# Performance work log

Measured on AMD Instinct MI355X. Metric: run time of the kernel, lower is better.

## Reference

```python
"""Hybrid decoder trunk: DEPTH layers of a parallel-branch (Griffin-style gated merge) residual block.

Each layer computes:
  h = RMSNorm(x)
  z = h @ W_in  (one combined projection; columns split among SSM input, short-conv B/C/x,
                 attention q/k/v and three D_MODEL-wide branch gates)
  branch A: S5-style complex-diagonal SSM (32 groups x 16 channels, 64-dim complex state per group,
            ZOH discretisation, associative scan), y = Re(C s) + D u, GELU, GLU
  branch B: short gated convolution  y = B * causal_dwconv3(C * x)
  branch C: sliding-window (128) grouped-query attention with per-head sinks and a T5 relative
            position bias table shared by all layers, computed over banded 128-blocks
  merge:    m = sum_r sigmoid(gate_r) * (branch_r @ W_branch[r]);  x += m @ W_out
  x += SwiGLU(RMSNorm(x))
  x += sigmoid(RMSNorm(x) @ W_pg) * (p[i] @ W_pp)      (per-layer input embedding)
Final RMSNorm.

Inputs: x (BATCH, SEQ, D_MODEL), p (DEPTH, BATCH, SEQ, 256), parameters stacked over DEPTH.
Output: (BATCH, SEQ, D_MODEL).
"""
import math
import jax, jax.numpy as jnp
from jax import lax

D_MODEL = 1024
BATCH = 4
SEQ = 8192
DEPTH = 4

PLE_DIM = 256
BRANCH_WIDTH = 512
N_BRANCH = 3
SSM_WIDTH = BRANCH_WIDTH
SSM_GROUP = 16
SSM_GROUPS = SSM_WIDTH // SSM_GROUP
SSM_STATE = 64
DT_MIN = 1e-3
DT_MAX = 1e-1
CONV_WIDTH = BRANCH_WIDTH
CONV_TAPS = 3
HEAD_DIM = 64
N_Q_HEADS = BRANCH_WIDTH // HEAD_DIM
N_KV_HEADS = 2
GQA_GROUP = N_Q_HEADS // N_KV_HEADS
ATTN_WIDTH = N_Q_HEADS * HEAD_DIM
KV_WIDTH = N_KV_HEADS * HEAD_DIM
WINDOW = 128
BLOCK = WINDOW
ATTN_SCALE = 1.0 / math.sqrt(HEAD_DIM)
REL_BUCKETS = 32
REL_MAX_DIST = 128
FFN_HIDDEN = -(-8 * D_MODEL // (3 * 256)) * 256
RMS_EPS = 1e-6

IN_SIZES = (SSM_WIDTH, CONV_WIDTH, CONV_WIDTH, CONV_WIDTH, ATTN_WIDTH, KV_WIDTH, KV_WIDTH, N_BRANCH * D_MODEL)
IN_WIDTH = SSM_WIDTH + 3 * CONV_WIDTH + ATTN_WIDTH + 2 * KV_WIDTH + N_BRANCH * D_MODEL


def rms_norm(x, g):
    xf = x.astype(jnp.float32)
    y = xf * lax.rsqrt(jnp.mean(xf * xf, axis=-1, keepdims=True) + RMS_EPS)
    return (y * g.astype(jnp.float32)).astype(x.dtype)


def split_columns(z):
    offs, acc = [], 0
    for s in IN_SIZES[:-1]:
        acc += s
        offs.append(acc)
    return jnp.split(z, offs, axis=-1)


def t5_bucket(dist):
    exact = REL_BUCKETS // 2
    df = jnp.maximum(dist, 1).astype(jnp.float32)
    large = exact + (jnp.log(df / exact) / math.log(REL_MAX_DIST / exact) * (REL_BUCKETS - exact)).astype(jnp.int32)
    large = jnp.minimum(large, REL_BUCKETS - 1)
    return jnp.where(dist < exact, dist, large)


def band_bias_and_mask(rel_table, n_blocks):
    qi = jnp.arange(BLOCK)[:, None]
    kj = jnp.arange(2 * BLOCK)[None, :]
    dist = qi + BLOCK - kj
    band = (dist >= 0) & (dist < WINDOW)
    bucket = t5_bucket(jnp.clip(dist, 0, REL_MAX_DIST - 1))
    bias = jnp.transpose(rel_table[bucket], (2, 0, 1)).astype(jnp.float32)
    blk = jnp.arange(n_blocks)[:, None, None]
    valid = band[None] & ((blk > 0) | (kj[None] >= BLOCK))
    return bias, valid


def s5_ssm(u, lam_re, lam_im, b_re, b_im, c_re, c_im, d_skip, log_dt, w_glu):
    bsz, seq, _ = u.shape
    ug = u.reshape(bsz, seq, SSM_GROUPS, SSM_GROUP)
    dt = jnp.exp(log_dt)[:, None]
    mag = jnp.exp(lam_re * dt)
    ang = lam_im * dt
    a_re = mag * jnp.cos(ang)
    a_im = mag * jnp.sin(ang)
    den = lam_re * lam_re + lam_im * lam_im
    nr = a_re - 1.0
    coef_re = (nr * lam_re + a_im * lam_im) / den
    coef_im = (a_im * lam_re - nr * lam_im) / den
    bb_re = coef_re[..., None] * b_re - coef_im[..., None] * b_im
    bb_im = coef_re[..., None] * b_im + coef_im[..., None] * b_re
    bu_re = jnp.einsum('bsgp,gnp->bsgn', ug, bb_re)
    bu_im = jnp.einsum('bsgp,gnp->bsgn', ug, bb_im)
    a_re_t = jnp.broadcast_to(a_re[None, None], (1, seq, SSM_GROUPS, SSM_STATE))
    a_im_t = jnp.broadcast_to(a_im[None, None], (1, seq, SSM_GROUPS, SSM_STATE))

    def combine(left, right):
        a1r, a1i, b1r, b1i = left
        a2r, a2i, b2r, b2i = right
        return (a2r * a1r - a2i * a1i,
                a2r * a1i + a2i * a1r,
                a2r * b1r - a2i * b1i + b2r,
                a2r * b1i + a2i * b1r + b2i)

    _, _, h_re, h_im = lax.associative_scan(combine, (a_re_t, a_im_t, bu_re, bu_im), axis=1)
    y = jnp.einsum('gpn,bsgn->bsgp', c_re, h_re) - jnp.einsum('gpn,bsgn->bsgp', c_im, h_im)
    y = y.reshape(bsz, seq, SSM_WIDTH) + d_skip * u
    y = jax.nn.gelu(y)
    return y * jax.nn.sigmoid(y @ w_glu)


def short_conv(b_gate, c_gate, xc, conv_w):
    v = c_gate * xc
    vp = jnp.pad(v, ((0, 0), (CONV_TAPS - 1, 0), (0, 0)))
    seq = v.shape[1]
    y = conv_w[0] * vp[:, 0:seq] + conv_w[1] * vp[:, 1:seq + 1] + conv_w[2] * vp[:, 2:seq + 2]
    return b_gate * y


def swa_attention(q, k, v, sinks, bias, valid):
    bsz, seq, _ = q.shape
    nb = seq // BLOCK
    qb = q.reshape(bsz, nb, BLOCK, N_KV_HEADS, GQA_GROUP, HEAD_DIM)

    def with_prev(t):
        tb = t.reshape(bsz, nb, BLOCK, N_KV_HEADS, HEAD_DIM)
        prev = jnp.pad(tb, ((0, 0), (1, 0), (0, 0), (0, 0), (0, 0)))[:, :-1]
        return jnp.concatenate([prev, tb], axis=2)

    kb = with_prev(k)
    vb = with_prev(v)
    s = jnp.einsum('bnqhgd,bnkhd->bnhgqk', qb, kb).astype(jnp.float32) * ATTN_SCALE
    s = s + bias.reshape(N_KV_HEADS, GQA_GROUP, BLOCK, 2 * BLOCK)
    s = jnp.where(valid[None, :, None, None], s, -jnp.inf)
    sink = sinks.astype(jnp.float32).reshape(N_KV_HEADS, GQA_GROUP)[None, None, :, :, None, None]
    m = jnp.maximum(jnp.max(s, axis=-1, keepdims=True), sink)
    pexp = jnp.exp(s - m)
    w = pexp / (jnp.sum(pexp, axis=-1, keepdims=True) + jnp.exp(sink - m))
    o = jnp.einsum('bnhgqk,bnkhd->bnqhgd', w.astype(v.dtype), vb)
    return o.reshape(bsz, seq, ATTN_WIDTH)


def setup_inputs(seed: int = 0) -> dict:
    key = jax.random.key(seed)
    ks = jax.random.split(key, 26)
    f32 = jnp.float32

    def nrm(k, shape, scale):
        return jax.random.normal(k, shape, f32) * scale

    n_idx = jnp.arange(SSM_STATE, dtype=f32)
    log_dt = jax.random.uniform(ks[10], (DEPTH, SSM_GROUPS), f32, math.log(DT_MIN), math.log(DT_MAX))
    return {
        "x": nrm(ks[0], (BATCH, SEQ, D_MODEL), 1.0),
        "p": nrm(ks[1], (DEPTH, BATCH, SEQ, PLE_DIM), 1.0),
        "rel_bias": nrm(ks[2], (REL_BUCKETS, N_Q_HEADS), 0.1),
        "norm_mix": 1.0 + nrm(ks[3], (DEPTH, D_MODEL), 0.02),
        "w_in": nrm(ks[4], (DEPTH, D_MODEL, IN_WIDTH), D_MODEL ** -0.5),
        "ssm_lambda_re": -0.5 + nrm(ks[5], (DEPTH, SSM_GROUPS, SSM_STATE), 0.01),
        "ssm_lambda_im": jnp.pi * n_idx + nrm(ks[6], (DEPTH, SSM_GROUPS, SSM_STATE), 0.01),
        "ssm_b_re": nrm(ks[7], (DEPTH, SSM_GROUPS, SSM_STATE, SSM_GROUP), (2 * SSM_GROUP) ** -0.5),
        "ssm_b_im": nrm(ks[8], (DEPTH, SSM_GROUPS, SSM_STATE, SSM_GROUP), (2 * SSM_GROUP) ** -0.5),
        "ssm_c_re": nrm(ks[9], (DEPTH, SSM_GROUPS, SSM_GROUP, SSM_STATE), SSM_STATE ** -0.5),
        "ssm_c_im": nrm(ks[11], (DEPTH, SSM_GROUPS, SSM_GROUP, SSM_STATE), SSM_STATE ** -0.5),
        "ssm_d": nrm(ks[12], (DEPTH, SSM_WIDTH), 1.0),
        "ssm_log_dt": log_dt,
        "ssm_w_glu": nrm(ks[13], (DEPTH, SSM_WIDTH, SSM_WIDTH), SSM_WIDTH ** -0.5),
        "conv_w": nrm(ks[14], (DEPTH, CONV_TAPS, CONV_WIDTH), CONV_TAPS ** -0.5),
        "attn_sinks": nrm(ks[15], (DEPTH, N_Q_HEADS), 0.5),
        "w_branch": nrm(ks[16], (DEPTH, N_BRANCH, BRANCH_WIDTH, D_MODEL), BRANCH_WIDTH ** -0.5),
        "w_out": nrm(ks[17], (DEPTH, D_MODEL, D_MODEL), D_MODEL ** -0.5),
        "norm_ffn": 1.0 + nrm(ks[18], (DEPTH, D_MODEL), 0.02),
        "w_ffn_in": nrm(ks[19], (DEPTH, D_MODEL, 2 * FFN_HIDDEN), D_MODEL ** -0.5),
        "w_ffn_out": nrm(ks[20], (DEPTH, FFN_HIDDEN, D_MODEL), FFN_HIDDEN ** -0.5),
        "norm_ple": 1.0 + nrm(ks[21], (DEPTH, D_MODEL), 0.02),
        "w_ple_gate": nrm(ks[22], (DEPTH, D_MODEL, D_MODEL), D_MODEL ** -0.5),
        "w_ple_proj": nrm(ks[23], (DEPTH, PLE_DIM, D_MODEL), PLE_DIM ** -0.5),
        "norm_final": 1.0 + nrm(ks[24], (D_MODEL,), 0.02),
    }


def reference(x, p, rel_bias, norm_mix, w_in, ssm_lambda_re, ssm_lambda_im, ssm_b_re, ssm_b_im,
              ssm_c_re, ssm_c_im, ssm_d, ssm_log_dt, ssm_w_glu, conv_w, attn_sinks, w_branch, w_out,
              norm_ffn, w_ffn_in, w_ffn_out, norm_ple, w_ple_gate, w_ple_proj, norm_final):
    seq = x.shape[1]
    bias, valid = band_bias_and_mask(rel_bias, seq // BLOCK)
    for i in range(DEPTH):
        h = rms_norm(x, norm_mix[i])
        z = h @ w_in[i]
        u, cb, cc, cx, q, k, v, gates = split_columns(z)
        y_ssm = s5_ssm(u, ssm_lambda_re[i], ssm_lambda_im[i], ssm_b_re[i], ssm_b_im[i],
                       ssm_c_re[i], ssm_c_im[i], ssm_d[i], ssm_log_dt[i], ssm_w_glu[i])
        y_conv = short_conv(cb, cc, cx, conv_w[i])
        y_attn = swa_attention(q, k, v, attn_sinks[i], bias, valid)
        g = jax.nn.sigmoid(gates)
        merged = (g[..., 0:D_MODEL] * (y_ssm @ w_branch[i, 0])
                  + g[..., D_MODEL:2 * D_MODEL] * (y_conv @ w_branch[i, 1])
                  + g[..., 2 * D_MODEL:3 * D_MODEL] * (y_attn @ w_branch[i, 2]))
        x = x + merged @ w_out[i]
        hf = rms_norm(x, norm_ffn[i]) @ w_ffn_in[i]
        x = x + (jax.nn.silu(hf[..., :FFN_HIDDEN]) * hf[..., FFN_HIDDEN:]) @ w_ffn_out[i]
        pg = jax.nn.sigmoid(rms_norm(x, norm_ple[i]) @ w_ple_gate[i])
        x = x + pg * (p[i] @ w_ple_proj[i])
    return rms_norm(x, norm_final)
```

## Files before the change

### kernel.hip

```cpp
#include <hip/hip_runtime.h>
#include <hip/hip_cooperative_groups.h>
#include <cstdio>
namespace cg = cooperative_groups;

#define LAS __attribute__((address_space(3)))
typedef unsigned short bf16_t;
typedef short bf16x8 __attribute__((ext_vector_type(8)));
typedef float f32x4 __attribute__((ext_vector_type(4)));
typedef unsigned u32x4 __attribute__((ext_vector_type(4)));
typedef unsigned u32x2 __attribute__((ext_vector_type(2)));

#ifndef N_LAYERS
#define N_LAYERS 4
#endif

constexpr int T_TOK = 32768, SEQ = 8192, DM = 1024, ZW = 2816, INW = 5888, FFH = 2816;
constexpr int LCH = 32;
constexpr size_t MiB = 1048576;
constexpr size_t OFF_WB = 0, WB_BYTES = 36 * MiB, OFF_PB = 72 * MiB, PB_BYTES = 16 * MiB, OFF_XB0 = 104 * MiB, OFF_SSQ = 168 * MiB, SSQ_BYTES = 2 * MiB,
                 OFF_ZB = 174 * MiB, OFF_YI = 350 * MiB, OFF_MG = 382 * MiB, OFF_TG = 446 * MiB, OFF_MO = 470 * MiB, OFF_S = 478 * MiB, OFF_H = 494 * MiB,
                 OFF_VT = 510 * MiB, OFF_KT = 518 * MiB, OFF_AL = 522 * MiB, OFF_BIAS = 522 * MiB + 65536, OFF_GT = 523 * MiB, OFF_BAR = 528 * MiB;
constexpr size_t W_IN = 0, W_G = 2883584, W_GLU = 6029312, W_BR = 6291456, W_OUT = 7864320, W_FFI = 8912896, W_FFO = 14680064, W_PG = 17563648, W_PP = 18612224;

struct Params {
    const float *x, *p, *rel_bias, *norm_mix, *w_in, *lam_re, *lam_im, *b_re, *b_im, *c_re, *c_im, *ssm_d, *log_dt, *w_glu, *conv_w, *sinks, *w_branch, *w_out,
        *norm_ffn, *w_ffn_in, *w_ffn_out, *norm_ple, *w_ple_gate, *w_ple_proj, *norm_final;
    float* out; unsigned char* ws;
};

__device__ __forceinline__ int ltid() { int t = threadIdx.x; asm volatile("" : "+v"(t)); return t; }
__device__ __forceinline__ unsigned cvt_pk_bf16(float lo, float hi) { unsigned r; asm volatile("v_cvt_pk_bf16_f32 %0, %1, %2" : "=v"(r) : "v"(lo), "v"(hi)); return r; }
__device__ __forceinline__ float bf_lo(unsigned w) { return __uint_as_float(w << 16); }
__device__ __forceinline__ float bf_hi(unsigned w) { return __uint_as_float(w & 0xffff0000u); }
__device__ __forceinline__ float sigmoidf_(float v) { return __builtin_amdgcn_rcpf(1.0f + __expf(-v)); }
__device__ __forceinline__ float gelu_tanh(float y) { const float z = 1.5957691216057308f * (y + 0.044715f * y * y * y); return y * sigmoidf_(z); }
__device__ __forceinline__ u32x4 pack8(const f32x4 a, const f32x4 b) { u32x4 w; w.x = cvt_pk_bf16(a[0], a[1]); w.y = cvt_pk_bf16(a[2], a[3]); w.z = cvt_pk_bf16(b[0], b[1]); w.w = cvt_pk_bf16(b[2], b[3]); return w; }
__device__ __forceinline__ void unpack8(const u32x4 w, f32x4& a, f32x4& b) { a[0] = bf_lo(w.x); a[1] = bf_hi(w.x); a[2] = bf_lo(w.y); a[3] = bf_hi(w.y); b[0] = bf_lo(w.z); b[1] = bf_hi(w.z); b[2] = bf_lo(w.w); b[3] = bf_hi(w.w); }
__device__ __forceinline__ unsigned pack4_u8(const f32x4 v) { const unsigned q0 = (unsigned)(v[0] * 255.0f + 0.5f), q1 = (unsigned)(v[1] * 255.0f + 0.5f), q2 = (unsigned)(v[2] * 255.0f + 0.5f), q3 = (unsigned)(v[3] * 255.0f + 0.5f);
    return q0 | (q1 << 8) | (q2 << 16) | (q3 << 24); }
__device__ __forceinline__ unsigned pack4_u8c(const f32x4 v) { const unsigned q0 = (unsigned)fmaxf(v[0] * 255.0f + 0.5f, 1.0f), q1 = (unsigned)fmaxf(v[1] * 255.0f + 0.5f, 1.0f), q2 = (unsigned)fmaxf(v[2] * 255.0f + 0.5f, 1.0f), q3 = (unsigned)fmaxf(v[3] * 255.0f + 0.5f, 1.0f);
    return q0 | (q1 << 8) | (q2 << 16) | (q3 << 24); }
__device__ __forceinline__ f32x4 unpack4_raw(const unsigned w) { f32x4 v; v[0] = (float)(w & 0xffu); v[1] = (float)((w >> 8) & 0xffu); v[2] = (float)((w >> 16) & 0xffu); v[3] = (float)(w >> 24); return v; }
__device__ __forceinline__ f32x4 unpack4_u8(const unsigned w) { f32x4 v; v[0] = (float)(w & 0xffu); v[1] = (float)((w >> 8) & 0xffu); v[2] = (float)((w >> 16) & 0xffu); v[3] = (float)(w >> 24); return v * (1.0f / 255.0f); }
__device__ __forceinline__ float row_rs(const float* ssq, int row) {
    float s = 0.f;
#pragma unroll
    for (int pn = 0; pn < 4; ++pn)
#pragma unroll
        for (int j = 0; j < 4; ++j) s += __uint_as_float(__hip_atomic_load((unsigned*)(ssq + ((size_t)pn * T_TOK + row) * 4 + j), __ATOMIC_RELAXED, __HIP_MEMORY_SCOPE_AGENT));
    return rsqrtf(s * (1.0f / 1024.0f) + 1e-6f);
}

constexpr int BM = 256, BK = 64, HALF = 128, HTB = HALF * BK * 2, STAGE_BYTES = 8 * HTB;
__device__ __forceinline__ int lds_byte(int r, int c) { const int st = (r >> 4) * 2 + (c >> 5), rr = r & 15, cc = c & 31, ob = rr * 64 + cc * 2; return st * 1024 + (ob ^ (((ob >> 9) & 1) << 5)); }
__device__ __forceinline__ void stage_rc(int b, int& R, int& C) { const int st = b / 1024, sb = b % 1024, swz = sb ^ (((sb >> 9) & 1) << 5); R = (st >> 1) * 16 + swz / 64; C = (st & 1) * 32 + (swz % 64) / 2; }
__device__ __forceinline__ int perm32(int rho) { const int n = rho >> 4, i = rho & 15; return 8 * (i >> 2) + 4 * n + (i & 3); }

enum { K_WIN = 0, K_SSM1, K_SSM2, K_GLU, K_MG_G, K_MG_B, K_XADD, K_FFI, K_PP, K_PLE };
enum { PH_WIN = 0, PH_SSM1, PH_SSM2, PH_GLU, PH_MERGE, PH_WOUT, PH_FFI, PH_FFO, PH_PLE };

struct Unit {
    const char* A; const char* B;
    int pm, pn, aux, ord;
};
struct Shape { unsigned rsA, ssA, Kb; int nt, kind; };
template <int PH, int SUB> __device__ __forceinline__ constexpr Shape shape_of() {
    switch (PH) {
    case PH_WIN: return Shape{2048u, 32u, 1024u, 16, K_WIN};
    case PH_SSM1: return Shape{(unsigned)(LCH * 32), 32u, 512u, 8, K_SSM1};
    case PH_SSM2: return Shape{32u * 256u * 2u, 32u, 256u, 4, K_SSM2};
    case PH_GLU: return Shape{32u, (unsigned)(T_TOK * 32), 512u, 8, K_GLU};
    case PH_MERGE: return (SUB & 1) == 0 ? Shape{2048u, 32u, 1024u, 16, K_MG_G} : Shape{(unsigned)(ZW * 2), 32u, 512u, 8, K_MG_B};
    case PH_WOUT: return Shape{2048u, 32u, 1024u, 16, K_XADD};
    case PH_FFI: return Shape{2048u, 32u, 1024u, 16, K_FFI};
    case PH_FFO: return Shape{(unsigned)(ZW * 2), 32u, (unsigned)FFH, 44, K_XADD};
    default: return SUB == 0 ? Shape{512u, 32u, 256u, 4, K_PP} : Shape{2048u, 32u, 1024u, 16, K_PLE};
    }
}

__device__ __forceinline__ void tile_map(int wgid, int nM, int nN, int& pm, int& pn) {
    const int nwg = nM * nN; { const int q = nwg / 8, r = nwg % 8, xcd = wgid % 8, off = wgid / 8; wgid = (xcd < r ? xcd * (q + 1) : r * (q + 1) + (xcd - r) * q) + off; }
    const int nig = 8 * nN, gid = wgid / nig, fm = gid * 8, gsz = (nM - fm) < 8 ? (nM - fm) : 8;
    pm = fm + ((wgid % nig) % gsz); pn = (wgid % nig) / gsz;
}

template <int PH, int SUB> __device__ __forceinline__ bool sched_next(unsigned char* ws, int layer, int i, Unit& u, const void* ug = nullptr) {
    const int G = gridDim.x, c = blockIdx.x;
    const char* wb = (const char*)ws + OFF_WB + (size_t)(layer & 1) * WB_BYTES;
    const char* xb0 = (const char*)ws + OFF_XB0; const char* zb = (const char*)ws + OFF_ZB; const char* mg = (const char*)ws + OFF_MG;
    u.aux = 0; u.ord = i;
    if constexpr (PH == PH_WIN) { const int L = i * G + c; if (L >= 128 * 11) return false; tile_map(L, 128, 11, u.pm, u.pn);
        u.A = xb0 + (size_t)u.pm * 256 * 2048; u.B = wb + W_IN * 2 + (size_t)u.pn * 256 * 2048; return true; }
    if constexpr (PH == PH_SSM1) { const int L = i * G + c; if (L >= 384) return false; const int g = L / 12, rem = L % 12; u.pm = rem / 3; u.pn = rem % 3; u.aux = g;
        u.A = (const char*)ug + ((size_t)g * T_TOK + (size_t)u.pm * 256 * LCH) * 32; u.B = (const char*)ws + OFF_TG + ((size_t)g * 768 + u.pn * 256) * 512 * 2; return true; }
    if constexpr (PH == PH_SSM2) { const int L = i * G + c; if (L >= 256) return false; const int g = L / 8; u.pm = (L % 8) / 2; u.pn = L % 2; u.aux = g;
        u.A = (const char*)ws + OFF_H + ((size_t)u.pm * 256 * 32 + g) * 256 * 2; u.B = (const char*)ws + OFF_MO + ((size_t)g * 512 + u.pn * 256) * 256 * 2; return true; }
    if constexpr (PH == PH_GLU) { const int L = i * G + c; if (L >= 256) return false; tile_map(L, 128, 2, u.pm, u.pn);
        u.A = (const char*)ws + OFF_YI + (size_t)u.pm * 256 * 32; u.B = wb + W_GLU * 2 + (size_t)u.pn * 256 * 512 * 2; return true; }
    if constexpr (PH == PH_MERGE) { const int ui = i / 3, r = i % 3, L = ui * G + c; if (L >= 512) return false; tile_map(L, 128, 4, u.pm, u.pn); u.aux = r; u.ord = ui;
        if constexpr ((SUB & 1) == 0) { u.A = xb0 + (size_t)u.pm * 256 * 2048; u.B = wb + W_G * 2 + ((size_t)r * 1024 + u.pn * 256) * 2048; }
        else { u.A = zb + ((size_t)u.pm * 256 * ZW + (r == 0 ? 1024 : (r == 1 ? 512 : 2048))) * 2; u.B = wb + W_BR * 2 + ((size_t)r * 1024 + u.pn * 256) * 1024; }
        return true; }
    if constexpr (PH == PH_WOUT) { const int L = i * G + c; if (L >= 512) return false; tile_map(L, 128, 4, u.pm, u.pn);
        u.A = mg + (size_t)u.pm * 256 * 2048; u.B = wb + W_OUT * 2 + (size_t)u.pn * 256 * 2048; return true; }
    if constexpr (PH == PH_FFI) { const int L = i * G + c; if (L >= 128 * 22) return false; tile_map(L, 128, 22, u.pm, u.pn);
        u.A = xb0 + (size_t)u.pm * 256 * 2048; u.B = wb + W_FFI * 2 + (size_t)u.pn * 256 * 2048; return true; }
    if constexpr (PH == PH_FFO) { const int L = i * G + c; if (L >= 512) return false; tile_map(L, 128, 4, u.pm, u.pn); u.aux = 1;
        u.A = zb + (size_t)u.pm * 256 * ZW * 2; u.B = wb + W_FFO * 2 + (size_t)u.pn * 256 * FFH * 2; return true; }
    if constexpr (PH == PH_PLE) { const int L = i * G + c; if (L >= 512) return false; tile_map(L, 128, 4, u.pm, u.pn);
        if constexpr (SUB == 0) { u.A = (const char*)ws + OFF_PB + (size_t)(layer & 1) * PB_BYTES + (size_t)u.pm * 256 * 512; u.B = wb + W_PP * 2 + (size_t)u.pn * 256 * 512; }
        else { u.A = mg + (size_t)u.pm * 256 * 2048; u.B = wb + W_PG * 2 + (size_t)u.pn * 256 * 2048; }
        return true; }
    return false;
}

#define MEMFENCE asm volatile("" ::: "memory")
struct Epi {
    unsigned char* ws; float* x; const float* dskip; int layer; const LAS float* rstab;
    __device__ __forceinline__ void load_rs(const float* ssq, int rbase, int fq, float (&rs)[8]) const {
        f32x4 q[8];
#pragma unroll
        for (int r8 = 0; r8 < 8; ++r8) q[r8] = *(const f32x4*)(ssq + (size_t)(rbase + (r8 >> 2) * 128 + (r8 & 3) * 16) * 16 + fq * 4);
#pragma unroll
// ... 39 lines not shown
                    } else { float* sp = (float*)(ws + OFF_S) + ((size_t)(R * 32 + g)) * 128 + cl; *(f32x4*)sp = acc[ai][0][m][0]; *(f32x4*)(sp + 4) = acc[ai][0][m][1]; } }
        }
        if constexpr (KIND == K_SSM2) { const int g = u.aux; const int ch = g * 16 + 8 * (fq & 1); const f32x4 d0 = *(const f32x4*)(dskip + ch), d1 = *(const f32x4*)(dskip + ch + 4);
#pragma unroll
            for (int ai = 0; ai < 2; ++ai)
#pragma unroll
                for (int mh = 0; mh < 2; ++mh) { u32x4 yv[2][2], uv[2][2];
#pragma unroll
                    for (int ml = 0; ml < 2; ++ml) { int R = rbase + ai * 128 + (mh * 2 + ml) * 16; asm volatile("" : "+v"(R));
#pragma unroll
                        for (int bj = 0; bj < 2; ++bj) { const int t = 16 * u.pn + 8 * bj + 2 * wc + (fq >> 1); const size_t tok = (size_t)R * LCH + t;
                            yv[ml][bj] = *(const u32x4*)(yi + ((size_t)g * T_TOK + tok) * 16 + 8 * (fq & 1)); uv[ml][bj] = *(const u32x4*)((const bf16_t*)x + ((size_t)g * T_TOK + tok) * 16 + 8 * (fq & 1)); } }
#pragma unroll
                    for (int ml = 0; ml < 2; ++ml) { const int m = mh * 2 + ml; int R = rbase + ai * 128 + m * 16; asm volatile("" : "+v"(R));
#pragma unroll
                        for (int bj = 0; bj < 2; ++bj) { const int t = 16 * u.pn + 8 * bj + 2 * wc + (fq >> 1); const size_t tok = (size_t)R * LCH + t;
                            f32x4 y0, y1, u0, u1; unpack8(yv[ml][bj], y0, y1); unpack8(uv[ml][bj], u0, u1);
                            y0 = acc[ai][bj][m][0] + y0 + d0 * u0; y1 = acc[ai][bj][m][1] + y1 + d1 * u1;
#pragma unroll
                            for (int j = 0; j < 4; ++j) { y0[j] = gelu_tanh(y0[j]); y1[j] = gelu_tanh(y1[j]); }
                            *(u32x4*)(yi + ((size_t)g * T_TOK + tok) * 16 + 8 * (fq & 1)) = pack8(y0, y1); } }
                    MEMFENCE; }
        }
        if constexpr (KIND == K_GLU) { u32x4 yv[2][4][2];
#pragma unroll
            for (int ai = 0; ai < 2; ++ai)
#pragma unroll
                for (int m = 0; m < 4; ++m) { int row = rbase + ai * 128 + m * 16; asm volatile("" : "+v"(row));
#pragma unroll
                    for (int bj = 0; bj < 2; ++bj) { const int col = u.pn * 256 + bj * 128 + cl; yv[ai][m][bj] = *(const u32x4*)(yi + ((size_t)(col >> 4) * T_TOK + row) * 16 + (col & 15)); } }
#pragma unroll
            for (int ai = 0; ai < 2; ++ai)
#pragma unroll
                for (int m = 0; m < 4; ++m) { int row = rbase + ai * 128 + m * 16; asm volatile("" : "+v"(row));
#pragma unroll
                    for (int bj = 0; bj < 2; ++bj) { const int col = u.pn * 256 + bj * 128 + cl; f32x4 y0, y1; unpack8(yv[ai][m][bj], y0, y1);
#pragma unroll
                        for (int j = 0; j < 4; ++j) { y0[j] *= sigmoidf_(acc[ai][bj][m][0][j]); y1[j] *= sigmoidf_(acc[ai][bj][m][1][j]); }
                        *(u32x4*)(zb + (size_t)row * ZW + 1024 + col) = pack8(y0, y1); }
                    MEMFENCE; }
        }
        if constexpr (KIND == K_MG_G) { float rs[8]; get_rs(u, wr, fr, rs);
            u32x4* gst = (u32x4*)((unsigned char*)x + 32 * MiB) + ((size_t)(blockIdx.x * 2 + (u.ord & 1)) * 3 + u.aux) * 4096;
#pragma unroll
            for (int ai = 0; ai < 2; ++ai)
#pragma unroll
                for (int m = 0; m < 4; ++m) { const float r = rs[ai * 4 + m]; u32x4 w;
#pragma unroll
                    for (int bj = 0; bj < 2; ++bj) { f32x4 a = acc[ai][bj][m][0] * r, b = acc[ai][bj][m][1] * r;
#pragma unroll
                        for (int j = 0; j < 4; ++j) { a[j] = sigmoidf_(a[j]); b[j] = sigmoidf_(b[j]); }
                        if (bj == 0) { w.x = pack4_u8c(a); w.y = pack4_u8c(b); } else { w.z = pack4_u8c(a); w.w = pack4_u8c(b); } }
                    gst[(ai * 4 + m) * 512 + tid] = w; MEMFENCE; }
        }
        if constexpr (KIND == K_PP) {
#pragma unroll
            for (int ai = 0; ai < 2; ++ai)
#pragma unroll
                for (int m = 0; m < 4; ++m)
#pragma unroll
                    for (int bj = 0; bj < 2; ++bj) { scr[((ai * 4 + m) * 2 + bj) * 512 + tid] = pack8(acc[ai][bj][m][0], acc[ai][bj][m][1]); if (bj == 1) MEMFENCE; }
        }
        if constexpr (KIND == K_MG_B) { const int r = u.aux;
            const u32x4* gst = (const u32x4*)((unsigned char*)x + 32 * MiB) + ((size_t)(blockIdx.x * 2 + (u.ord & 1)) * 3) * 4096;
#pragma unroll
            for (int ai = 0; ai < 2; ++ai)
#pragma unroll
                for (int mh = 0; mh < 2; ++mh) { u32x4 qa[2], qb[2];
#pragma unroll
                    for (int ml = 0; ml < 2; ++ml) { const int m = mh * 2 + ml; qa[ml] = gst[(size_t)r * 4096 + (ai * 4 + m) * 512 + tid]; qb[ml] = (r < 2) ? gst[(size_t)(r + 1) * 4096 + (ai * 4 + m) * 512 + tid] : qa[ml]; }
// ... 29 lines not shown
                    if (fq == 0) sso[((size_t)u.pn * T_TOK + row) * 4 + wc] = ss; }
                MEMFENCE; }
#undef XLOAD
        }
        if constexpr (KIND == K_PLE) {
            const bf16_t* xsrc = mg; float rs[8]; get_rs(u, wr, fr, rs);
#pragma unroll
            for (int ai = 0; ai < 2; ++ai)
#pragma unroll
                for (int mh = 0; mh < 2; ++mh) { u32x4 xv[2][2], pv[2][2];
#pragma unroll
                    for (int ml = 0; ml < 2; ++ml) { const int m = mh * 2 + ml; int row = rbase + ai * 128 + m * 16; asm volatile("" : "+v"(row));
#pragma unroll
                        for (int bj = 0; bj < 2; ++bj) { xv[ml][bj] = *(const u32x4*)(xsrc + (size_t)row * 1024 + u.pn * 256 + bj * 128 + cl); pv[ml][bj] = scr[((ai * 4 + m) * 2 + bj) * 512 + tid]; } }
#pragma unroll
                    for (int ml = 0; ml < 2; ++ml) { const int m = mh * 2 + ml; int row = rbase + ai * 128 + m * 16; asm volatile("" : "+v"(row)); float ss = 0.f; const float r = rs[ai * 4 + m];
#pragma unroll
                        for (int bj = 0; bj < 2; ++bj) { const size_t off = (size_t)row * 1024 + u.pn * 256 + bj * 128 + cl; f32x4 a = acc[ai][bj][m][0], b = acc[ai][bj][m][1], p0, p1, x0, x1;
                            unpack8(pv[ml][bj], p0, p1); unpack8(xv[ml][bj], x0, x1);
#pragma unroll
                            for (int j = 0; j < 4; ++j) { a[j] = sigmoidf_(a[j] * r) * p0[j]; b[j] = sigmoidf_(b[j] * r) * p1[j]; }
                            const f32x4 o0 = x0 + a, o1 = x1 + b;
                            *(u32x4*)(xb0 + off) = pack8(o0, o1);
                            ss += (o0[0] * o0[0] + o0[1] * o0[1]) + (o0[2] * o0[2] + o0[3] * o0[3]) + (o1[0] * o1[0] + o1[1] * o1[1]) + (o1[2] * o1[2] + o1[3] * o1[3]); }
                        ss += __shfl_xor(ss, 16); ss += __shfl_xor(ss, 32);
                        if (fq == 0) ssq0[((size_t)u.pn * T_TOK + row) * 4 + wc] = ss; }
                    MEMFENCE; }
        }
        if constexpr (KIND == K_FFI) { bf16_t* act = zb; float rs[8]; get_rs(u, wr, fr, rs);
#pragma unroll
            for (int ai = 0; ai < 2; ++ai)
#pragma unroll
                for (int m = 0; m < 4; ++m) { int row = rbase + ai * 128 + m * 16; asm volatile("" : "+v"(row)); const float r = rs[ai * 4 + m]; f32x4 o[2];
#pragma unroll
                    for (int n = 0; n < 2; ++n) { const f32x4 g = acc[ai][0][m][n] * r, v = acc[ai][1][m][n] * r;
#pragma unroll
                        for (int j = 0; j < 4; ++j) o[n][j] = g[j] * sigmoidf_(g[j]) * v[j]; }
                    *(u32x4*)(act + (size_t)row * ZW + u.pn * 128 + cl) = pack8(o[0], o[1]); MEMFENCE; }
        }
    }
};


template <int PH, int SUB> __device__ __forceinline__ void rs_fill(LAS unsigned char* lds, const Epi& E) {
    constexpr int kind = shape_of<PH, SUB>().kind;
    if constexpr ((kind == K_WIN || kind == K_MG_G || kind == K_FFI || kind == K_PLE) && !(PH == PH_MERGE && SUB != 0)) {
        const int tidx = ltid();
        const float* ssq = (const float*)(E.ws + OFF_SSQ + (kind == K_FFI ? SSQ_BYTES : (kind == K_PLE ? 2 * SSQ_BYTES : 0)));
        LAS float* tab = (LAS float*)(lds + STAGE_BYTES + 16);
        for (int i = 0; i < 12; ++i) { Unit u; if (!sched_next<PH, SUB>(E.ws, E.layer, i, u)) break;
            const int r = tidx >> 1, hf = tidx & 1; const size_t row = (size_t)(u.pm * 256 + r); f32x4 a, b;
            { unsigned* pa = (unsigned*)(ssq + ((size_t)(2 * hf) * T_TOK + row) * 4); unsigned* pb = (unsigned*)(ssq + ((size_t)(2 * hf + 1) * T_TOK + row) * 4);
#pragma unroll
              for (int j = 0; j < 4; ++j) { a[j] = __uint_as_float(__hip_atomic_load(pa + j, __ATOMIC_RELAXED, __HIP_MEMORY_SCOPE_AGENT)); b[j] = __uint_as_float(__hip_atomic_load(pb + j, __ATOMIC_RELAXED, __HIP_MEMORY_SCOPE_AGENT)); } }
            float t = ((a[0] + a[1]) + (a[2] + a[3])) + ((b[0] + b[1]) + (b[2] + b[3])); t += __shfl_xor(t, 1);
            if (hf == 0) tab[u.ord * 256 + r] = rsqrtf(t * (1.0f / 1024.0f) + 1e-6f); }
        __syncthreads();
    }
}
template <int PH, int SUB = 0> __device__ __forceinline__ void gemm_phase(LAS unsigned char* lds, const Epi& E) {
    rs_fill<PH, SUB>(lds, E);
    int tid = threadIdx.x; asm volatile("" : "+v"(tid));
    const int wid = __builtin_amdgcn_readfirstlane(tid >> 6), lane = tid & 63, wr = wid >> 2, wc = wid & 3, fr = lane & 15, fq = lane >> 4;
    int R0, C0; stage_rc(tid * 16, R0, C0);
    const unsigned Rb0 = (unsigned)((R0 & ~31) + perm32(R0 & 31)), c1 = (unsigned)(C0 >> 4), c0b = (unsigned)((C0 & 15) * 2);
    const unsigned ldsw = (unsigned)wid * 1024u;
    const int aoff = lds_byte(wr * 64 + fr, fq * 8), boff = lds_byte(wc * 32 + fr, fq * 8);
    constexpr Shape cs = shape_of<PH, SUB>();
    const unsigned cA0 = (unsigned)R0 * cs.rsA + c1 * cs.ssA + c0b, cB0 = (Rb0 * cs.Kb + (unsigned)C0) * 2u;
    constexpr size_t chA = (size_t)128 * cs.rsA, ckA = (size_t)4 * cs.ssA, chB = (size_t)256 * cs.Kb, qA = (size_t)64 * cs.rsA, qB = (size_t)128 * cs.Kb, kB = 128;
    constexpr int nt = cs.nt;
#define G_SA(b, h) (((b) * 2 + (h)) * HTB)
#define G_SB(b, h) ((4 + (b) * 2 + (h)) * HTB)
#define G_STAGE(bufoff, gbase, o0, h64) do { \
        __builtin_amdgcn_global_load_lds((const unsigned*)((const char*)(gbase) + (o0)), (LAS unsigned*)(lds + (bufoff) + ldsw), 16, 0, 0); \
        __builtin_amdgcn_global_load_lds((const unsigned*)((const char*)(gbase) + (h64) + (o0)), (LAS unsigned*)(lds + (bufoff) + ldsw + 8192), 16, 0, 0); } while (0)
#define G_LDA(dst, b, h) do { _Pragma("unroll") for (int m = 0; m < 4; ++m) _Pragma("unroll") for (int k = 0; k < 2; ++k) dst[m][k] = *(const LAS bf16x8*)(lds + G_SA(b, h) + aoff + m * 2048 + k * 1024); } while (0)
#define G_LDB(dst, b, h) do { _Pragma("unroll") for (int n = 0; n < 2; ++n) _Pragma("unroll") for (int k = 0; k < 2; ++k) dst[n][k] = *(const LAS bf16x8*)(lds + G_SB(b, h) + boff + n * 2048 + k * 1024); } while (0)
#define G_MMA(ai, bj, At, Bt) do { __builtin_amdgcn_s_setprio(1); _Pragma("unroll") for (int m = 0; m < 4; ++m) _Pragma("unroll") for (int n = 0; n < 2; ++n) _Pragma("unroll") for (int k = 0; k < 2; ++k) \
        acc[ai][bj][m][n] = __builtin_amdgcn_mfma_f32_16x16x32_bf16(Bt[n][k], At[m][k], acc[ai][bj][m][n], 0, 0, 0); __builtin_amdgcn_s_setprio(0); } while (0)
#define G_WAIT_V(n) asm volatile("s_waitcnt vmcnt(" #n ")" ::: "memory")
#define G_WAIT_L(n) asm volatile("s_waitcnt lgkmcnt(" #n ")" ::: "memory")
#define G_BAR __builtin_amdgcn_s_barrier()
#define G_SCHED __builtin_amdgcn_sched_barrier(0)
    Unit cur, nxt; int ui = 0;
    if (!sched_next<PH, SUB>(E.ws, E.layer, 0, cur, E.x)) return;
    f32x4 acc[2][2][4][2];
#pragma unroll
    for (int a = 0; a < 2; ++a)
#pragma unroll
        for (int b = 0; b < 2; ++b)
#pragma unroll
            for (int m = 0; m < 4; ++m)
#pragma unroll
                for (int n = 0; n < 2; ++n) acc[a][b][m][n] = (f32x4){0.f, 0.f, 0.f, 0.f};
    bf16x8 At[4][2], B0[2][2], B1[2][2];
    const char* cA = cur.A; const char* cB = cur.B;
    G_STAGE(G_SB(0, 0), cB, cB0, qB); G_STAGE(G_SA(0, 0), cA, cA0, qA); G_STAGE(G_SB(0, 1), cB + chB, cB0, qB); G_STAGE(G_SA(0, 1), cA + chA, cA0, qA);
    if (wr == 1) G_BAR;
    G_WAIT_V(4); G_BAR;
    G_STAGE(G_SB(1, 0), cB + kB, cB0, qB); G_STAGE(G_SA(1, 0), cA + ckA, cA0, qA); G_STAGE(G_SB(1, 1), cB + chB + kB, cB0, qB);
    G_WAIT_V(6); G_BAR;
    for (;;) {
// ... 63 lines not shown
        else if (mapkind == 2) { if (np >= 1024 && np < 2048) { const int pq = (np - 1024) >> 8, c = np & 255; sc = (c < 128) ? (1024 + pq * 128 + c) : (1536 + pq * 128 + (c - 128)); } else sc = np; }
        else { const int pn = np >> 8, c = np & 255; sc = (c < 128) ? (pn * 128 + c) : (FFH + pn * 128 + (c - 128)); }
        float v[32];
#pragma unroll
        for (int rr = 0; rr < 32; ++rr) v[rr] = src[(size_t)(k0 + w * 32 + rr) * ld + sc];
        if (scale) {
#pragma unroll
            for (int rr = 0; rr < 32; ++rr) v[rr] *= scale[k0 + w * 32 + rr]; }
#pragma unroll
        for (int rr = 0; rr < 32; rr += 2) *(unsigned*)(tile + lane * 258 + w * 32 + rr) = cvt_pk_bf16(v[rr], v[rr + 1]);
        __syncthreads();
#pragma unroll
        for (int i = 0; i < 4; ++i) { const int idx = tidx + i * 512, nn = idx >> 5, k8 = idx & 31; const unsigned* tp = (const unsigned*)(tile + nn * 258 + k8 * 8); u32x4 o; o.x = tp[0]; o.y = tp[1]; o.z = tp[2]; o.w = tp[3];
            *(u32x4*)(dst + (size_t)(n0 + nn) * K + k0 + k8 * 8) = o; }
        __syncthreads();
    }
}
__device__ __forceinline__ void convert_layer(unsigned char* smem, const Params& P, int layer, int skip) {
    const int tidx = ltid();
    if ((int)blockIdx.x < skip) return;
    const int vb = blockIdx.x - skip, vG = gridDim.x - skip;
    bf16_t* wb = (bf16_t*)(P.ws + OFF_WB + (size_t)(layer & 1) * WB_BYTES);
    convert_job(smem, P.w_in + (size_t)layer * DM * INW, INW, 0, 2, ZW, DM, P.norm_mix + layer * DM, wb + W_IN, vb, vG);
    convert_job(smem, P.w_in + (size_t)layer * DM * INW, INW, ZW, 0, 3072, DM, P.norm_mix + layer * DM, wb + W_G, vb, vG);
    convert_job(smem, P.w_glu + (size_t)layer * 512 * 512, 512, 0, 0, 512, 512, nullptr, wb + W_GLU, vb, vG);
    for (int r = 0; r < 3; ++r) convert_job(smem, P.w_branch + ((size_t)layer * 3 + r) * 512 * 1024, 1024, 0, 0, 1024, 512, nullptr, wb + W_BR + (size_t)r * 1024 * 512, vb, vG);
    convert_job(smem, P.w_out + (size_t)layer * DM * DM, DM, 0, 0, DM, DM, nullptr, wb + W_OUT, vb, vG);
    convert_job(smem, P.w_ffn_in + (size_t)layer * DM * 2 * FFH, 2 * FFH, 0, 1, 2 * FFH, DM, P.norm_ffn + layer * DM, wb + W_FFI, vb, vG);
    convert_job(smem, P.w_ffn_out + (size_t)layer * FFH * DM, DM, 0, 0, DM, FFH, nullptr, wb + W_FFO, vb, vG);
    convert_job(smem, P.w_ple_gate + (size_t)layer * DM * DM, DM, 0, 0, DM, DM, P.norm_ple + layer * DM, wb + W_PG, vb, vG);
    convert_job(smem, P.w_ple_proj + (size_t)layer * 256 * DM, DM, 0, 0, DM, 256, nullptr, wb + W_PP, vb, vG);
    const f32x4* ps = (const f32x4*)(P.p + (size_t)layer * T_TOK * 256); u32x4* pd = (u32x4*)(P.ws + OFF_PB + (size_t)(layer & 1) * PB_BYTES);
    for (size_t i = (size_t)vb * 512 + tidx; i < (size_t)T_TOK * 256 / 8; i += (size_t)vG * 512) pd[i] = pack8(ps[2 * i], ps[2 * i + 1]);
}

__device__ __forceinline__ void a_pow(float lr, float li, float dt, int tau, float& re, float& im) {
    const float mag = __expf(lr * dt * (float)tau);
    double rev = (double)li * (double)dt * (double)tau * 0.15915494309189535; rev -= rint(rev);
    const double q = rint(rev * 4.0), th = (rev * 4.0 - q) * 1.5707963267948966, t2 = th * th;
    const double sn = th * (1.0 + t2 * (-1.0 / 6 + t2 * (1.0 / 120 + t2 * (-1.0 / 5040 + t2 * (1.0 / 362880 + t2 * (-1.0 / 39916800))))));
    const double cs = 1.0 + t2 * (-0.5 + t2 * (1.0 / 24 + t2 * (-1.0 / 720 + t2 * (1.0 / 40320 + t2 * (-1.0 / 3628800 + t2 * (1.0 / 479001600))))));
    const int qi = ((int)q) & 3; double c, s;
    if (qi == 0) { c = cs; s = sn; } else if (qi == 1) { c = -sn; s = cs; } else if (qi == 2) { c = -cs; s = -sn; } else { c = sn; s = -cs; }
    re = mag * (float)c; im = mag * (float)s;
}
__device__ __forceinline__ void ssm_group_tables(const Params& P, int layer, int g, int tau0, int ntau, float2* AT, float2* BB, float2* CC) {
    const int tidx = ltid();
// ... 133 lines not shown
#pragma unroll
            for (int pp = 0; pp < 5; ++pp) { const int tA = w + 2 * pp, tB = tA + 1, cA_ = tA < 15 ? tA : 15, cB_ = tB < 15 ? tB : 15;
                u32x4 pw; pw.x = cvt_pk_bf16(sc[2 * pp][0], sc[2 * pp][1]); pw.y = cvt_pk_bf16(sc[2 * pp][2], sc[2 * pp][3]); pw.z = cvt_pk_bf16(sc[2 * pp + 1][0], sc[2 * pp + 1][1]); pw.w = cvt_pk_bf16(sc[2 * pp + 1][2], sc[2 * pp + 1][3]);
                bf16x8 Pf; __builtin_memcpy(&Pf, &pw, 16);
#pragma unroll
                for (int dt = 0; dt < 4; ++dt) { const bf16_t* vr = Vl + (16 * dt + ql) * 264 + 4 * q4; const u32x2 va = *(const u32x2*)(vr + 16 * cA_), vb = *(const u32x2*)(vr + 16 * cB_);
                    u32x4 vw; vw.x = va.x; vw.y = va.y; vw.z = vb.x; vw.w = vb.y; bf16x8 Vf; __builtin_memcpy(&Vf, &vw, 16);
                    o[dt] = __builtin_amdgcn_mfma_f32_16x16x32_bf16(Pf, Vf, o[dt], 0, 0, 0); } }
#pragma unroll
            for (int j = 0; j < 4; ++j) { const float li = __shfl(linv, 4 * q4 + j); bf16_t* op = zb + ((size_t)(b * SEQ + s0 + 16 * w + 4 * q4 + j)) * ZW + 2048 + h * 64 + ql;
#pragma unroll
                for (int dt = 0; dt < 4; ++dt) op[16 * dt] = (bf16_t)(cvt_pk_bf16(o[dt][j] * li, 0.f) & 0xffff); }
        }
    }
}

__device__ __forceinline__ void x_init(const Params& P) {
    const int tidx = ltid();
    const int lane = tidx & 63, gw = blockIdx.x * 8 + (tidx >> 6), nw = gridDim.x * 8;
    bf16_t* xb0 = (bf16_t*)(P.ws + OFF_XB0); float* ssq0 = (float*)(P.ws + OFF_SSQ);
    for (int row = gw; row < T_TOK; row += nw) { float ss = 0.f;
#pragma unroll
        for (int k = 0; k < 4; ++k) { const size_t o = (size_t)row * 1024 + k * 256 + lane * 4; const f32x4 v = *(const f32x4*)(P.x + o);
            u32x2 w; w.x = cvt_pk_bf16(v[0], v[1]); w.y = cvt_pk_bf16(v[2], v[3]); *(u32x2*)(xb0 + o) = w; ss += (v[0] * v[0] + v[1] * v[1]) + (v[2] * v[2] + v[3] * v[3]); }
#pragma unroll
        for (int o = 32; o >= 1; o >>= 1) ss += __shfl_xor(ss, o);
        if (lane < 16) ssq0[((size_t)(lane >> 2) * T_TOK + row) * 4 + (lane & 3)] = lane == 0 ? ss : 0.f; }
}
__device__ __forceinline__ void bias_table(const Params& P) {
    const int tidx = ltid();
    if (blockIdx.x == 0) for (int i = tidx; i < 1024; i += 512) { const int h = i >> 7, dist = i & 127; int bucket;
        if (dist < 16) bucket = dist; else { bucket = 16 + (int)(logf((float)dist / 16.0f) / 2.0794415416798357f * 16.0f); bucket = bucket < 31 ? bucket : 31; }
        ((float*)(P.ws + OFF_BIAS))[i] = P.rel_bias[bucket * 8 + h]; }
}
__device__ __forceinline__ void final_norm(const Params& P) {
    const int tidx = ltid();
    const float* ssq0 = (const float*)(P.ws + OFF_SSQ); const bf16_t* xb0 = (const bf16_t*)(P.ws + OFF_XB0);
    const int lane = tidx & 63, gw = blockIdx.x * 8 + (tidx >> 6), nw = gridDim.x * 8;
    f32x4 g[4];
#pragma unroll
    for (int k = 0; k < 4; ++k) g[k] = *(const f32x4*)(P.norm_final + k * 256 + lane * 4);
    for (int row = gw; row < T_TOK; row += nw) {
        float t = 0.f; if (lane < 16) t = __uint_as_float(__hip_atomic_load((unsigned*)(ssq0 + ((size_t)(lane >> 2) * T_TOK + row) * 4 + (lane & 3)), __ATOMIC_RELAXED, __HIP_MEMORY_SCOPE_AGENT));
#pragma unroll
        for (int o = 8; o >= 1; o >>= 1) t += __shfl_xor(t, o);
        const float rs = rsqrtf(__shfl(t, 0) * (1.0f / 1024.0f) + 1e-6f);
#pragma unroll
// ... 142 lines not shown
```

Baseline: 6.252 ms.

## Compute branch-gate projection in FP8 with scaled weights and FP8 activation copies

New measurement: 6.169 ms. No clear change (-1.3%).

```diff
diff --git a/kernel.hip b/kernel.hip
--- a/kernel.hip
+++ b/kernel.hip
@@ -42,6 +42,11 @@
     return q0 | (q1 << 8) | (q2 << 16) | (q3 << 24); }
 __device__ __forceinline__ f32x4 unpack4_raw(const unsigned w) { f32x4 v; v[0] = (float)(w & 0xffu); v[1] = (float)((w >> 8) & 0xffu); v[2] = (float)((w >> 16) & 0xffu); v[3] = (float)(w >> 24); return v; }
 __device__ __forceinline__ f32x4 unpack4_u8(const unsigned w) { f32x4 v; v[0] = (float)(w & 0xffu); v[1] = (float)((w >> 8) & 0xffu); v[2] = (float)((w >> 16) & 0xffu); v[3] = (float)(w >> 24); return v * (1.0f / 255.0f); }
+__device__ __forceinline__ unsigned pack4_fp8(float a, float b, float c, float d) { unsigned w = 0u; w = __builtin_amdgcn_cvt_pk_fp8_f32(a, b, w, false); w = __builtin_amdgcn_cvt_pk_fp8_f32(c, d, w, true); return w; }
+typedef long i64x2 __attribute__((ext_vector_type(2)));
+__device__ __forceinline__ f32x4 mma_fp8(const bf16x8 b, const bf16x8 a, f32x4 c) { i64x2 bb, aa; __builtin_memcpy(&bb, &b, 16); __builtin_memcpy(&aa, &a, 16);
+    c = __builtin_amdgcn_mfma_f32_16x16x32_fp8_fp8(bb.x, aa.x, c, 0, 0, 0); c = __builtin_amdgcn_mfma_f32_16x16x32_fp8_fp8(bb.y, aa.y, c, 0, 0, 0); return c; }
+constexpr float GATE_WSCALE = 64.0f;
 __device__ __forceinline__ float row_rs(const float* ssq, int row) {
     float s = 0.f;
 #pragma unroll
@@ -70,7 +75,7 @@
     case PH_SSM1: return Shape{(unsigned)(LCH * 32), 32u, 512u, 8, K_SSM1};
     case PH_SSM2: return Shape{32u * 256u * 2u, 32u, 256u, 4, K_SSM2};
     case PH_GLU: return Shape{32u, (unsigned)(T_TOK * 32), 512u, 8, K_GLU};
-    case PH_MERGE: return (SUB & 1) == 0 ? Shape{2048u, 32u, 1024u, 16, K_MG_G} : Shape{(unsigned)(ZW * 2), 32u, 512u, 8, K_MG_B};
+    case PH_MERGE: return (SUB & 1) == 0 ? Shape{(unsigned)(ZW * 2), 32u, 512u, 8, K_MG_G} : Shape{(unsigned)(ZW * 2), 32u, 512u, 8, K_MG_B};
     case PH_WOUT: return Shape{2048u, 32u, 1024u, 16, K_XADD};
     case PH_FFI: return Shape{2048u, 32u, 1024u, 16, K_FFI};
     case PH_FFO: return Shape{(unsigned)(ZW * 2), 32u, (unsigned)FFH, 44, K_XADD};
@@ -98,7 +103,7 @@
     if constexpr (PH == PH_GLU) { const int L = i * G + c; if (L >= 256) return false; tile_map(L, 128, 2, u.pm, u.pn);
         u.A = (const char*)ws + OFF_YI + (size_t)u.pm * 256 * 32; u.B = wb + W_GLU * 2 + (size_t)u.pn * 256 * 512 * 2; return true; }
     if constexpr (PH == PH_MERGE) { const int ui = i / 3, r = i % 3, L = ui * G + c; if (L >= 512) return false; tile_map(L, 128, 4, u.pm, u.pn); u.aux = r; u.ord = ui;
-        if constexpr ((SUB & 1) == 0) { u.A = xb0 + (size_t)u.pm * 256 * 2048; u.B = wb + W_G * 2 + ((size_t)r * 1024 + u.pn * 256) * 2048; }
+        if constexpr ((SUB & 1) == 0) { u.A = zb + (size_t)u.pm * 256 * ZW * 2; u.B = wb + W_G * 2 + ((size_t)r * 1024 + u.pn * 256) * 1024; }
         else { u.A = zb + ((size_t)u.pm * 256 * ZW + (r == 0 ? 1024 : (r == 1 ? 512 : 2048))) * 2; u.B = wb + W_BR * 2 + ((size_t)r * 1024 + u.pn * 256) * 1024; }
         return true; }
     if constexpr (PH == PH_WOUT) { const int L = i * G + c; if (L >= 512) return false; tile_map(L, 128, 4, u.pm, u.pn);
@@ -184,30 +189,28 @@
                             *(u32x4*)(yi + ((size_t)g * T_TOK + tok) * 16 + 8 * (fq & 1)) = pack8(y0, y1); } }
                     MEMFENCE; }
         }
-        if constexpr (KIND == K_GLU) { u32x4 yv[2][4][2];
-#pragma unroll
-            for (int ai = 0; ai < 2; ++ai)
+        if constexpr (KIND == K_GLU) {
+#pragma unroll
+            for (int ai = 0; ai < 2; ++ai) { u32x4 yv[4][2];
 #pragma unroll
                 for (int m = 0; m < 4; ++m) { int row = rbase + ai * 128 + m * 16; asm volatile("" : "+v"(row));
 #pragma unroll
-                    for (int bj = 0; bj < 2; ++bj) { const int col = u.pn * 256 + bj * 128 + cl; yv[ai][m][bj] = *(const u32x4*)(yi + ((size_t)(col >> 4) * T_TOK + row) * 16 + (col & 15)); } }
-#pragma unroll
-            for (int ai = 0; ai < 2; ++ai)
+                    for (int bj = 0; bj < 2; ++bj) { const int col = u.pn * 256 + bj * 128 + cl; yv[m][bj] = *(const u32x4*)(yi + ((size_t)(col >> 4) * T_TOK + row) * 16 + (col & 15)); } }
 #pragma unroll
                 for (int m = 0; m < 4; ++m) { int row = rbase + ai * 128 + m * 16; asm volatile("" : "+v"(row));
 #pragma unroll
-                    for (int bj = 0; bj < 2; ++bj) { const int col = u.pn * 256 + bj * 128 + cl; f32x4 y0, y1; unpack8(yv[ai][m][bj], y0, y1);
+                    for (int bj = 0; bj < 2; ++bj) { const int col = u.pn * 256 + bj * 128 + cl; f32x4 y0, y1; unpack8(yv[m][bj], y0, y1);
 #pragma unroll
                         for (int j = 0; j < 4; ++j) { y0[j] *= sigmoidf_(acc[ai][bj][m][0][j]); y1[j] *= sigmoidf_(acc[ai][bj][m][1][j]); }
-                        *(u32x4*)(zb + (size_t)row * ZW + 1024 + col) = pack8(y0, y1); }
-                    MEMFENCE; }
+                        *(u32x4*)(zb + (size_t)row * ZW + 1024 + col) = pack8(y0, y1); } }
+                MEMFENCE; }
         }
         if constexpr (KIND == K_MG_G) { float rs[8]; get_rs(u, wr, fr, rs);
             u32x4* gst = (u32x4*)((unsigned char*)x + 32 * MiB) + ((size_t)(blockIdx.x * 2 + (u.ord & 1)) * 3 + u.aux) * 4096;
 #pragma unroll
             for (int ai = 0; ai < 2; ++ai)
 #pragma unroll
-                for (int m = 0; m < 4; ++m) { const float r = rs[ai * 4 + m]; u32x4 w;
+                for (int m = 0; m < 4; ++m) { const float r = rs[ai * 4 + m] * (1.0f / GATE_WSCALE); u32x4 w;
 #pragma unroll
                     for (int bj = 0; bj < 2; ++bj) { f32x4 a = acc[ai][bj][m][0] * r, b = acc[ai][bj][m][1] * r;
 #pragma unroll
@@ -283,6 +286,7 @@
                             for (int j = 0; j < 4; ++j) { a[j] = sigmoidf_(a[j] * r) * p0[j]; b[j] = sigmoidf_(b[j] * r) * p1[j]; }
                             const f32x4 o0 = x0 + a, o1 = x1 + b;
                             *(u32x4*)(xb0 + off) = pack8(o0, o1);
+                            { u32x2 w8; w8.x = pack4_fp8(o0[0], o0[1], o0[2], o0[3]); w8.y = pack4_fp8(o1[0], o1[1], o1[2], o1[3]); *(u32x2*)((unsigned char*)zb + (size_t)row * (ZW * 2) + u.pn * 256 + bj * 128 + cl) = w8; }
                             ss += (o0[0] * o0[0] + o0[1] * o0[1]) + (o0[2] * o0[2] + o0[3] * o0[3]) + (o1[0] * o1[0] + o1[1] * o1[1]) + (o1[2] * o1[2] + o1[3] * o1[3]); }
                         ss += __shfl_xor(ss, 16); ss += __shfl_xor(ss, 32);
                         if (fq == 0) ssq0[((size_t)u.pn * T_TOK + row) * 4 + wc] = ss; }
@@ -327,7 +331,7 @@
     const unsigned Rb0 = (unsigned)((R0 & ~31) + perm32(R0 & 31)), c1 = (unsigned)(C0 >> 4), c0b = (unsigned)((C0 & 15) * 2);
     const unsigned ldsw = (unsigned)wid * 1024u;
     const int aoff = lds_byte(wr * 64 + fr, fq * 8), boff = lds_byte(wc * 32 + fr, fq * 8);
-    constexpr Shape cs = shape_of<PH, SUB>();
+    constexpr Shape cs = shape_of<PH, SUB>(); constexpr bool FP8 = (PH == PH_MERGE && (SUB & 1) == 0);
     const unsigned cA0 = (unsigned)R0 * cs.rsA + c1 * cs.ssA + c0b, cB0 = (Rb0 * cs.Kb + (unsigned)C0) * 2u;
     constexpr size_t chA = (size_t)128 * cs.rsA, ckA = (size_t)4 * cs.ssA, chB = (size_t)256 * cs.Kb, qA = (size_t)64 * cs.rsA, qB = (size_t)128 * cs.Kb, kB = 128;
     constexpr int nt = cs.nt;
@@ -338,8 +342,9 @@
         __builtin_amdgcn_global_load_lds((const unsigned*)((const char*)(gbase) + (h64) + (o0)), (LAS unsigned*)(lds + (bufoff) + ldsw + 8192), 16, 0, 0); } while (0)
 #define G_LDA(dst, b, h) do { _Pragma("unroll") for (int m = 0; m < 4; ++m) _Pragma("unroll") for (int k = 0; k < 2; ++k) dst[m][k] = *(const LAS bf16x8*)(lds + G_SA(b, h) + aoff + m * 2048 + k * 1024); } while (0)
 #define G_LDB(dst, b, h) do { _Pragma("unroll") for (int n = 0; n < 2; ++n) _Pragma("unroll") for (int k = 0; k < 2; ++k) dst[n][k] = *(const LAS bf16x8*)(lds + G_SB(b, h) + boff + n * 2048 + k * 1024); } while (0)
-#define G_MMA(ai, bj, At, Bt) do { __builtin_amdgcn_s_setprio(1); _Pragma("unroll") for (int m = 0; m < 4; ++m) _Pragma("unroll") for (int n = 0; n < 2; ++n) _Pragma("unroll") for (int k = 0; k < 2; ++k) \
-        acc[ai][bj][m][n] = __builtin_amdgcn_mfma_f32_16x16x32_bf16(Bt[n][k], At[m][k], acc[ai][bj][m][n], 0, 0, 0); __builtin_amdgcn_s_setprio(0); } while (0)
+#define G_MMA(ai, bj, At, Bt) do { __builtin_amdgcn_s_setprio(1); _Pragma("unroll") for (int m = 0; m < 4; ++m) _Pragma("unroll") for (int n = 0; n < 2; ++n) _Pragma("unroll") for (int k = 0; k < 2; ++k) { \
+        if constexpr (FP8) acc[ai][bj][m][n] = mma_fp8(Bt[n][k], At[m][k], acc[ai][bj][m][n]); \
+        else acc[ai][bj][m][n] = __builtin_amdgcn_mfma_f32_16x16x32_bf16(Bt[n][k], At[m][k], acc[ai][bj][m][n], 0, 0, 0); } __builtin_amdgcn_s_setprio(0); } while (0)
 #define G_WAIT_V(n) asm volatile("s_waitcnt vmcnt(" #n ")" ::: "memory")
 #define G_WAIT_L(n) asm volatile("s_waitcnt lgkmcnt(" #n ")" ::: "memory")
 #define G_BAR __builtin_amdgcn_s_barrier()
@@ -449,7 +454,11 @@
     const int vb = blockIdx.x - skip, vG = gridDim.x - skip;
     bf16_t* wb = (bf16_t*)(P.ws + OFF_WB + (size_t)(layer & 1) * WB_BYTES);
     convert_job(smem, P.w_in + (size_t)layer * DM * INW, INW, 0, 2, ZW, DM, P.norm_mix + layer * DM, wb + W_IN, vb, vG);
-    convert_job(smem, P.w_in + (size_t)layer * DM * INW, INW, ZW, 0, 3072, DM, P.norm_mix + layer * DM, wb + W_G, vb, vG);
+    { const float* src = P.w_in + (size_t)layer * DM * INW + ZW; const float* gain = P.norm_mix + layer * DM; unsigned char* dst = (unsigned char*)(wb + W_G);
+      for (size_t idx = (size_t)vb * 512 + tidx; idx < (size_t)3072 * 128; idx += (size_t)vG * 512) { const int n = (int)(idx % 3072), k8 = (int)(idx / 3072); float v[8];
+#pragma unroll
+          for (int j = 0; j < 8; ++j) v[j] = src[(size_t)(k8 * 8 + j) * INW + n] * gain[k8 * 8 + j] * GATE_WSCALE;
+          u32x2 w8; w8.x = pack4_fp8(v[0], v[1], v[2], v[3]); w8.y = pack4_fp8(v[4], v[5], v[6], v[7]); *(u32x2*)(dst + (size_t)n * 1024 + k8 * 8) = w8; } }
     convert_job(smem, P.w_glu + (size_t)layer * 512 * 512, 512, 0, 0, 512, 512, nullptr, wb + W_GLU, vb, vG);
     for (int r = 0; r < 3; ++r) convert_job(smem, P.w_branch + ((size_t)layer * 3 + r) * 512 * 1024, 1024, 0, 0, 1024, 512, nullptr, wb + W_BR + (size_t)r * 1024 * 512, vb, vG);
     convert_job(smem, P.w_out + (size_t)layer * DM * DM, DM, 0, 0, DM, DM, nullptr, wb + W_OUT, vb, vG);
@@ -629,7 +638,8 @@
     for (int row = gw; row < T_TOK; row += nw) { float ss = 0.f;
 #pragma unroll
         for (int k = 0; k < 4; ++k) { const size_t o = (size_t)row * 1024 + k * 256 + lane * 4; const f32x4 v = *(const f32x4*)(P.x + o);
-            u32x2 w; w.x = cvt_pk_bf16(v[0], v[1]); w.y = cvt_pk_bf16(v[2], v[3]); *(u32x2*)(xb0 + o) = w; ss += (v[0] * v[0] + v[1] * v[1]) + (v[2] * v[2] + v[3] * v[3]); }
+            u32x2 w; w.x = cvt_pk_bf16(v[0], v[1]); w.y = cvt_pk_bf16(v[2], v[3]); *(u32x2*)(xb0 + o) = w;
+            *(unsigned*)(P.ws + OFF_ZB + (size_t)row * (ZW * 2) + k * 256 + lane * 4) = pack4_fp8(v[0], v[1], v[2], v[3]); ss += (v[0] * v[0] + v[1] * v[1]) + (v[2] * v[2] + v[3] * v[3]); }
 #pragma unroll
         for (int o = 32; o >= 1; o >>= 1) ss += __shfl_xor(ss, o);
         if (lane < 16) ssq0[((size_t)(lane >> 2) * T_TOK + row) * 4 + (lane & 3)] = lane == 0 ? ss : 0.f; }
```
